# Kernel tuning notes

Hardware: AMD Instinct MI355X
Metric: run time of the kernel (lower is better)

## Reference

```python
import jax, jax.numpy as jnp
from jax import lax
import numpy as np


D_MODEL = 1024
BATCH = 8
SEQ = 8192
DEPTH = 1
DEC_BATCH = 8
DEC_SEQ = 2048

GRID_W = 64
PLE_DIM = 256
POOL_WIDTH = 1024
POOL_GROUPS = 4
POOL_GROUP_WIDTH = POOL_WIDTH // POOL_GROUPS
POOL_WINDOWS = (2, 4, 8, 16)
N_Q_HEADS = 16
N_KV_HEADS = 4
HEADS_PER_KV = N_Q_HEADS // N_KV_HEADS
HEAD_DIM = 64
Q_WIDTH = N_Q_HEADS * HEAD_DIM
KV_WIDTH = N_KV_HEADS * HEAD_DIM
ROPE_AXIS_DIM = HEAD_DIM // 2
ROPE_BASE = 10000.0
Q_BLOCK = 128
EPS = 1e-6
IN_SPLITS = (POOL_WIDTH, POOL_WIDTH, Q_WIDTH, KV_WIDTH, KV_WIDTH, Q_WIDTH, D_MODEL, D_MODEL)
IN_WIDTH = sum(IN_SPLITS)
SPLIT_POINTS = tuple(int(v) for v in np.cumsum(IN_SPLITS)[:-1])


def rms_norm(x, g):
    xf = x.astype(jnp.float32)
    y = xf * lax.rsqrt(jnp.mean(xf * xf, axis=-1, keepdims=True) + EPS)
    return (y * g.astype(jnp.float32)).astype(x.dtype)


def rope_1d(x, pos):
    dim = x.shape[-1]
    freqs = ROPE_BASE ** (-jnp.arange(0, dim, 2, dtype=jnp.float32) / dim)
    ang = pos[:, None] * freqs[None, :]
    cos = jnp.cos(ang)[None, :, None, :]
    sin = jnp.sin(ang)[None, :, None, :]
    xf = x.astype(jnp.float32)
    x1, x2 = xf[..., : dim // 2], xf[..., dim // 2:]
    out = jnp.concatenate([x1 * cos - x2 * sin, x2 * cos + x1 * sin], axis=-1)
    return out.astype(x.dtype)


def axial_rope(x, pos_row, pos_col):
    return jnp.concatenate([rope_1d(x[..., :ROPE_AXIS_DIM], pos_row),
                            rope_1d(x[..., ROPE_AXIS_DIM:], pos_col)], axis=-1)


def pool_mixer(u, pool_w, pool_scale):
    B, T, _ = u.shape
    uf = u.astype(jnp.float32)
    c = jnp.concatenate([jnp.zeros((B, 1, POOL_WIDTH), jnp.float32), jnp.cumsum(uf, axis=1)], axis=1)
    t = jnp.arange(T)
    groups = []
    for gi, w in enumerate(POOL_WINDOWS):
        sl = slice(gi * POOL_GROUP_WIDTH, (gi + 1) * POOL_GROUP_WIDTH)
        lo = jnp.clip(t - w // 2, 0, T)
        hi = jnp.clip(t + w - w // 2, 0, T)
        cnt = (hi - lo).astype(jnp.float32)
        cg = c[:, :, sl]
        mean = (cg[:, hi] - cg[:, lo]) / cnt[None, :, None]
        groups.append(mean - uf[..., sl])
    pooled = jnp.stack(groups, axis=2).astype(u.dtype)
    mixed = jnp.einsum('btgc,gcd->btgd', pooled, pool_w).reshape(B, T, POOL_WIDTH)
    return mixed * pool_scale


def block_attention(q, k, v):
    B, T, _, _ = q.shape
    n_blk = T // Q_BLOCK
    scale = HEAD_DIM ** -0.5
    qb = q.reshape(B, n_blk, Q_BLOCK, N_KV_HEADS, HEADS_PER_KV, HEAD_DIM)
    qb = jnp.moveaxis(qb, 1, 0)

    def one_block(qi):
        s = jnp.einsum('bqkgd,bskd->bkgqs', qi, k, preferred_element_type=jnp.float32) * scale
        p = jax.nn.softmax(s, axis=-1)
        return jnp.einsum('bkgqs,bskd->bqkgd', p.astype(v.dtype), v)

    o = lax.map(one_block, qb)
    return jnp.moveaxis(o, 0, 1).reshape(B, T, Q_WIDTH)


def encoder_layer(x, p_i, norm_pre, w_in, pool_w, pool_scale, w_branch_a, q_norm, k_norm,
                  w_branch_b, w_out, norm_post, ple_norm, w_ple_gate, w_ple_in):
    B, T, _ = x.shape
    rows = T // GRID_W
    pos_row = jnp.repeat(jnp.arange(rows, dtype=jnp.float32), GRID_W)
    pos_col = jnp.tile(jnp.arange(GRID_W, dtype=jnp.float32), rows)

    h = rms_norm(x, norm_pre)
    u = h @ w_in
    ua, za, q, k, v, zb, ma, mb = jnp.split(u, SPLIT_POINTS, axis=-1)

    a = pool_mixer(ua, pool_w, pool_scale) * jax.nn.silu(za)
    a = a @ w_branch_a

    q = rms_norm(q.reshape(B, T, N_Q_HEADS, HEAD_DIM), q_norm)
    k = rms_norm(k.reshape(B, T, N_KV_HEADS, HEAD_DIM), k_norm)
    v = v.reshape(B, T, N_KV_HEADS, HEAD_DIM)
    q = axial_rope(q, pos_row, pos_col)
    k = axial_rope(k, pos_row, pos_col)
    b = block_attention(q, k, v) * jax.nn.silu(zb)
    b = b @ w_branch_b

    merged = jax.nn.sigmoid(ma) * a + jax.nn.sigmoid(mb) * b
    x = x + rms_norm(merged @ w_out, norm_post)

    gate = jax.nn.sigmoid(rms_norm(x, ple_norm) @ w_ple_gate)
    return x + gate * (p_i @ w_ple_in)


def trunk(x, p, norm_pre, w_in, pool_w, pool_scale, w_branch_a, q_norm, k_norm,
          w_branch_b, w_out, norm_post, ple_norm, w_ple_gate, w_ple_in):
    for i in range(DEPTH):
        x = encoder_layer(x, p[i], norm_pre[i], w_in[i], pool_w[i], pool_scale[i], w_branch_a[i],
                          q_norm[i], k_norm[i], w_branch_b[i], w_out[i], norm_post[i],
                          ple_norm[i], w_ple_gate[i], w_ple_in[i])
    return x


def setup_inputs(seed: int = 0) -> dict:
    key = jax.random.key(seed)
    ks = jax.random.split(key, 20)
    f32 = jnp.float32

    def nrm(k, shape, scale=1.0):
        return jax.random.normal(k, shape, f32) * scale

    return {
        'x_prompt': nrm(ks[0], (BATCH, SEQ, D_MODEL)),
        'x_sample': nrm(ks[1], (DEC_BATCH, DEC_SEQ, D_MODEL)),
        'p_prompt': nrm(ks[2], (DEPTH, BATCH, SEQ, PLE_DIM)),
        'p_sample': nrm(ks[3], (DEPTH, DEC_BATCH, DEC_SEQ, PLE_DIM)),
        'norm_pre': 1.0 + nrm(ks[4], (DEPTH, D_MODEL), 0.05),
        'w_in': nrm(ks[5], (DEPTH, D_MODEL, IN_WIDTH), D_MODEL ** -0.5),
        'pool_w': nrm(ks[6], (DEPTH, POOL_GROUPS, POOL_GROUP_WIDTH, POOL_GROUP_WIDTH), POOL_GROUP_WIDTH ** -0.5),
        'pool_scale': 1.0 + nrm(ks[7], (DEPTH, POOL_WIDTH), 0.05),
        'w_branch_a': nrm(ks[8], (DEPTH, POOL_WIDTH, D_MODEL), POOL_WIDTH ** -0.5),
        'q_norm': 1.0 + nrm(ks[9], (DEPTH, HEAD_DIM), 0.05),
        'k_norm': 1.0 + nrm(ks[10], (DEPTH, HEAD_DIM), 0.05),
        'w_branch_b': nrm(ks[11], (DEPTH, Q_WIDTH, D_MODEL), Q_WIDTH ** -0.5),
        'w_out': nrm(ks[12], (DEPTH, D_MODEL, D_MODEL), D_MODEL ** -0.5),
        'norm_post': 1.0 + nrm(ks[13], (DEPTH, D_MODEL), 0.05),
        'ple_norm': 1.0 + nrm(ks[14], (DEPTH, D_MODEL), 0.05),
        'w_ple_gate': nrm(ks[15], (DEPTH, D_MODEL, D_MODEL), D_MODEL ** -0.5),
        'w_ple_in': nrm(ks[16], (DEPTH, PLE_DIM, D_MODEL), PLE_DIM ** -0.5),
    }


def reference(x_prompt, x_sample, p_prompt, p_sample, norm_pre, w_in, pool_w, pool_scale, w_branch_a,
              q_norm, k_norm, w_branch_b, w_out, norm_post, ple_norm, w_ple_gate, w_ple_in):
    y_prompt = trunk(x_prompt, p_prompt, norm_pre, w_in, pool_w, pool_scale, w_branch_a, q_norm, k_norm,
                     w_branch_b, w_out, norm_post, ple_norm, w_ple_gate, w_ple_in)
    y_sample = trunk(x_sample, p_sample, norm_pre, w_in, pool_w, pool_scale, w_branch_a, q_norm, k_norm,
                     w_branch_b, w_out, norm_post, ple_norm, w_ple_gate, w_ple_in)
    return (y_prompt, y_sample)
```

## Files before the change

kernel.hip:

```cpp
#include <hip/hip_runtime.h>
#include <hip/hip_cooperative_groups.h>
#include <hip/hip_bf16.h>
#include <cstdio>
#include <cstdint>
#include <cmath>
namespace cg = cooperative_groups;

namespace pg8 {
#define PG8_LAS __attribute__((address_space(3)))
typedef unsigned short bf16_t;
typedef short bf16x8 __attribute__((ext_vector_type(8)));
typedef float f32x4 __attribute__((ext_vector_type(4)));
typedef unsigned u32x4 __attribute__((ext_vector_type(4)));
constexpr int BM = 256, BK = 64, HALF = 128, HTB = HALF * BK * 2  , STAGE_BYTES = 8 * HTB, NXCD = 8, WGM = 8;

__host__ __device__ __forceinline__ int lds_byte(int r, int c) { const int st = (r >> 4) * 2 + (c >> 5), rr = r & 15, cc = c & 31, ob = rr * 64 + cc * 2; return st * 1024 + (ob ^ (((ob >> 9) & 1) << 5)); }
__host__ __device__ __forceinline__ void stage_rc(int b, int& R, int& C) { const int st = b / 1024, sb = b % 1024, swz = sb ^ (((sb >> 9) & 1) << 5); R = (st >> 1) * 16 + swz / 64; C = (st & 1) * 32 + (swz % 64) / 2; }
__host__ __device__ __forceinline__ int perm32(int rho) { const int n = rho >> 4, i = rho & 15; return 8 * (i >> 2) + 4 * n + (i & 3); }

struct Unit { int pm, pn; };
struct Gemm { const bf16_t* A; const bf16_t* A2; const bf16_t* Bt; int lda, ldb, K, K1; size_t a_pn_off; };

struct StaticOrder {
    int nM, nN, nwg, G, c;
// ... 12 lines not shown
__device__ __forceinline__ float bf_lo(unsigned w) { return __uint_as_float(w << 16); }
__device__ __forceinline__ float bf_hi(unsigned w) { return __uint_as_float(w & 0xffff0000u); }
__device__ __forceinline__ float fsigmoid(float x) { return __builtin_amdgcn_rcpf(1.0f + __builtin_amdgcn_exp2f(-1.4426950408889634f * x)); }
__device__ __forceinline__ float fsilu(float x) { return x * fsigmoid(x); }
__device__ __forceinline__ u32x4 pack8(const f32x4& v0, const f32x4& v1) { u32x4 w; w.x = cvt_pk_bf16(v0[0], v0[1]); w.y = cvt_pk_bf16(v0[2], v0[3]); w.z = cvt_pk_bf16(v1[0], v1[1]); w.w = cvt_pk_bf16(v1[2], v1[3]); return w; }
__device__ __forceinline__ void unpack8(const u32x4& w, f32x4& v0, f32x4& v1) { v0 = (f32x4){bf_lo(w.x), bf_hi(w.x), bf_lo(w.y), bf_hi(w.y)}; v1 = (f32x4){bf_lo(w.z), bf_hi(w.z), bf_lo(w.w), bf_hi(w.w)}; }

struct EpiIn {
    static constexpr bool PERM = true, AFTER_DRAIN = false, MID = false;
    bf16_t *ua, *sza, *q, *k, *v, *szb, *ma, *mb;
    __device__ __forceinline__ void operator()(const f32x4 (&acc)[2][2][4][2], const Unit& u, int wr, int wc, int fr, int fq) const {
        const int pn = u.pn; bf16_t* base; int ldc = 1024, ct; bool act = false;
        if (pn < 4) { base = ua; ct = pn; }
        else if (pn < 8) { base = sza; ct = pn - 4; act = true; }
        else if (pn < 12) { base = q; ct = pn - 8; }
        else if (pn == 12) { base = k; ct = 0; ldc = 256; }
        else if (pn == 13) { base = v; ct = 0; ldc = 256; }
        else if (pn < 18) { base = szb; ct = pn - 14; act = true; }
        else if (pn < 22) { base = ma; ct = pn - 18; }
        else { base = mb; ct = pn - 22; }
        int row0 = u.pm * BM + wr * 64 + fr, col0 = ct * BM + wc * 32 + 8 * fq; asm volatile("" : "+v"(row0), "+v"(col0));
#pragma unroll
        for (int ai = 0; ai < 2; ++ai)
#pragma unroll
            for (int m = 0; m < 4; ++m) { bf16_t* rowp = base + (size_t)(row0 + ai * HALF + m * 16) * ldc + col0;
#pragma unroll
                for (int bj = 0; bj < 2; ++bj) { f32x4 v0 = acc[ai][bj][m][0], v1 = acc[ai][bj][m][1];
                    if (act) {
#pragma unroll
                        for (int e = 0; e < 4; ++e) { v0[e] = fsilu(v0[e]); v1[e] = fsilu(v1[e]); } }
                    *(u32x4*)(rowp + bj * HALF) = pack8(v0, v1); } }
    }
};
struct EpiPlain {
    static constexpr bool PERM = true, AFTER_DRAIN = false, MID = false;
    bf16_t* O; int ldc;
    __device__ __forceinline__ void operator()(const f32x4 (&acc)[2][2][4][2], const Unit& u, int wr, int wc, int fr, int fq) const {
        int row0 = u.pm * BM + wr * 64 + fr, col0 = u.pn * BM + wc * 32 + 8 * fq; asm volatile("" : "+v"(row0), "+v"(col0));
#pragma unroll
        for (int ai = 0; ai < 2; ++ai)
#pragma unroll
            for (int m = 0; m < 4; ++m) { bf16_t* rowp = O + (size_t)(row0 + ai * HALF + m * 16) * ldc + col0;
#pragma unroll
                for (int bj = 0; bj < 2; ++bj) *(u32x4*)(rowp + bj * HALF) = pack8(acc[ai][bj][m][0], acc[ai][bj][m][1]); }
    }
};
struct EpiMerge {
    static constexpr bool PERM = true, AFTER_DRAIN = false, MID = true;
    bf16_t* O; const bf16_t* ma; const bf16_t* mb;
    __device__ __forceinline__ void mid(f32x4 (&acc)[2][2][4][2], const Unit& u, int wr, int wc, int fr, int fq) const {
        int row0 = u.pm * BM + wr * 64 + fr, col0 = u.pn * BM + wc * 32 + 8 * fq;
        asm volatile("" : "+v"(row0), "+v"(col0));
#pragma unroll
        for (int ai = 0; ai < 2; ++ai)
#pragma unroll
            for (int m = 0; m < 4; ++m) { const size_t off = (size_t)(row0 + ai * HALF + m * 16) * 1024 + col0;
#pragma unroll
                for (int bj = 0; bj < 2; ++bj) { const u32x4 aw = *(const u32x4*)(ma + off + bj * HALF), bw = *(const u32x4*)(mb + off + bj * HALF);
                    f32x4 a0, a1, b0, b1; unpack8(aw, a0, a1); unpack8(bw, b0, b1);
#pragma unroll
                    for (int e = 0; e < 4; ++e) {
                        const float ea0 = __builtin_amdgcn_exp2f(-1.4426950408889634f * a0[e]), ea1 = __builtin_amdgcn_exp2f(-1.4426950408889634f * a1[e]);
                        const float eb0 = __builtin_amdgcn_exp2f(-1.4426950408889634f * fmaxf(b0[e], -60.f)), eb1 = __builtin_amdgcn_exp2f(-1.4426950408889634f * fmaxf(b1[e], -60.f));
                        acc[ai][bj][m][0][e] *= (1.0f + eb0) * __builtin_amdgcn_rcpf(1.0f + ea0);
                        acc[ai][bj][m][1][e] *= (1.0f + eb1) * __builtin_amdgcn_rcpf(1.0f + ea1); } }
                asm volatile("" : "+v"(acc[ai][0][m][0]), "+v"(acc[ai][0][m][1]), "+v"(acc[ai][1][m][0]), "+v"(acc[ai][1][m][1]) :: "memory"); }
    }
    __device__ __forceinline__ void operator()(const f32x4 (&acc)[2][2][4][2], const Unit& u, int wr, int wc, int fr, int fq) const {
        int row0 = u.pm * BM + wr * 64 + fr, col0 = u.pn * BM + wc * 32 + 8 * fq; asm volatile("" : "+v"(row0), "+v"(col0));
#pragma unroll
        for (int ai = 0; ai < 2; ++ai)
#pragma unroll
            for (int m = 0; m < 4; ++m) { const size_t off = (size_t)(row0 + ai * HALF + m * 16) * 1024 + col0;
#pragma unroll
                for (int bj = 0; bj < 2; ++bj) { const u32x4 bw = *(const u32x4*)(mb + off + bj * HALF); f32x4 b0, b1; unpack8(bw, b0, b1); f32x4 v0 = acc[ai][bj][m][0], v1 = acc[ai][bj][m][1];
#pragma unroll
                    for (int e = 0; e < 4; ++e) { v0[e] *= fsigmoid(fmaxf(b0[e], -60.f)); v1[e] *= fsigmoid(fmaxf(b1[e], -60.f)); }
                    *(u32x4*)(O + off + bj * HALF) = pack8(v0, v1); } }
    }
};
struct EpiFinal {
    static constexpr bool PERM = true, AFTER_DRAIN = false, MID = false;
    float* out; const bf16_t* pe;
    __device__ __forceinline__ void operator()(const f32x4 (&acc)[2][2][4][2], const Unit& u, int wr, int wc, int fr, int fq) const {
        int row0 = u.pm * BM + wr * 64 + fr, col0 = u.pn * BM + wc * 32 + 8 * fq; asm volatile("" : "+v"(row0), "+v"(col0));
#pragma unroll
        for (int ai = 0; ai < 2; ++ai)
#pragma unroll
            for (int m = 0; m < 4; ++m) { const size_t off = (size_t)(row0 + ai * HALF + m * 16) * 1024 + col0;
#pragma unroll
                for (int bj = 0; bj < 2; ++bj) { const u32x4 pw = *(const u32x4*)(pe + off + bj * HALF); f32x4 p0, p1; unpack8(pw, p0, p1);
                    float* op = out + off + bj * HALF; const f32x4 x0 = *(const f32x4*)op, x1 = *(const f32x4*)(op + 4);
                    f32x4 g0 = acc[ai][bj][m][0], g1 = acc[ai][bj][m][1];
#pragma unroll
                    for (int e = 0; e < 4; ++e) { g0[e] = x0[e] + fsigmoid(g0[e]) * p0[e]; g1[e] = x1[e] + fsigmoid(g1[e]) * p1[e]; }
                    *(f32x4*)op = g0; *(f32x4*)(op + 4) = g1; } }
    }
};

struct DupOrder {
    StaticOrder S; int dup;
    __device__ void init(int M_, int N_, int G_, int c_, int dup_) { S.init(M_, N_, G_, c_); dup = dup_; }
    __device__ bool next(int i, Unit& u) const { if (dup > 1) { const int rounds = S.nwg / S.G; if (i >= dup * rounds) return false; i %= rounds; } return S.next(i, u); }
    __device__ __forceinline__ void a_ready(const Unit&) const {}
    __device__ __forceinline__ void done(const Unit&) const {}
};
template <class Epi, class Sched, bool ALIGN_EPI = false, bool SP2 = false>
__device__ __forceinline__ void gemm_phase(PG8_LAS unsigned char* lds, const Gemm g, const Sched& S, const Epi& E) {
    const int tid = threadIdx.x, wid = __builtin_amdgcn_readfirstlane(tid >> 6), lane = tid & 63, wr = wid >> 2, wc = wid & 3, fr = lane & 15, fq = lane >> 4;
    const int nt = g.K / BK, nth = g.K1 / BK;
    unsigned voffA[2], voffB[2];
#pragma unroll
    for (int i = 0; i < 2; ++i) { int R, C; stage_rc(tid * 16 + i * 8192, R, C); const int Rb = Epi::PERM ? ((R & ~31) + perm32(R & 31)) : R;
        voffA[i] = (unsigned)(R * g.lda + C) * 2u; voffB[i] = (unsigned)(Rb * g.ldb + C) * 2u; }
    const size_t kstep = (size_t)(BK * 2);
    const size_t hstepA = (size_t)HALF * g.lda * 2, hstepB = (size_t)HALF * g.ldb * 2;
    const size_t tstepA = 2 * hstepA, tstepB = 2 * hstepB;
    const unsigned ldsw = (unsigned)wid * 1024u;
    const int aoff = lds_byte(wr * 64 + fr, fq * 8), boff = lds_byte(wc * 32 + fr, fq * 8);
#define PG8_SA(b, h) (((b) * 2 + (h)) * HTB)
#define PG8_SB(b, h) ((4 + (b) * 2 + (h)) * HTB)
#define PG8_STAGE(bufoff, gbase, voff) do { _Pragma("unroll") for (int _i = 0; _i < 2; ++_i) \
        __builtin_amdgcn_global_load_lds((const unsigned*)((const char*)(gbase) + (voff)[_i]), (PG8_LAS unsigned*)(lds + (bufoff) + ldsw + _i * 8192), 16, 0, 0); } while (0)
#define PG8_LDA(dst, b, h) do { _Pragma("unroll") for (int m = 0; m < 4; ++m) _Pragma("unroll") for (int k = 0; k < 2; ++k) dst[m][k] = *(const PG8_LAS bf16x8*)(lds + PG8_SA(b, h) + aoff + m * 2048 + k * 1024); } while (0)
#define PG8_LDB(dst, b, h) do { _Pragma("unroll") for (int n = 0; n < 2; ++n) _Pragma("unroll") for (int k = 0; k < 2; ++k) dst[n][k] = *(const PG8_LAS bf16x8*)(lds + PG8_SB(b, h) + boff + n * 2048 + k * 1024); } while (0)
#define PG8_MMA(ai, bj, At, Bt) do { __builtin_amdgcn_s_setprio(1); _Pragma("unroll") for (int m = 0; m < 4; ++m) _Pragma("unroll") for (int n = 0; n < 2; ++n) _Pragma("unroll") for (int k = 0; k < 2; ++k) \
        acc[ai][bj][m][n] = __builtin_amdgcn_mfma_f32_16x16x32_bf16(Bt[n][k], At[m][k], acc[ai][bj][m][n], 0, 0, 0); __builtin_amdgcn_s_setprio(0); } while (0)
#define PG8_WAIT_V(n) asm volatile("s_waitcnt vmcnt(" #n ")" ::: "memory")
#define PG8_WAIT_L(n) asm volatile("s_waitcnt lgkmcnt(" #n ")" ::: "memory")
#define PG8_BAR __builtin_amdgcn_s_barrier()
#define PG8_SCHED __builtin_amdgcn_sched_barrier(0)
    Unit cur, nxt; int ui = 0;
    if (!S.next(0, cur)) return;
    f32x4 acc[2][2][4][2];
#pragma unroll
    for (int a = 0; a < 2; ++a)
#pragma unroll
        for (int b = 0; b < 2; ++b)
#pragma unroll
            for (int m = 0; m < 4; ++m)
#pragma unroll
                for (int n = 0; n < 2; ++n) acc[a][b][m][n] = (f32x4){0.f, 0.f, 0.f, 0.f};
    bf16x8 At[4][2], B0[2][2], B1[2][2];
    const char* cA = (const char*)g.A + (size_t)cur.pm * tstepA + (size_t)cur.pn * g.a_pn_off; const char* cA2 = (const char*)g.A2 + (size_t)cur.pm * tstepA; const char* cB = (const char*)g.Bt + (size_t)cur.pn * tstepB;
    S.a_ready(cur);
    if constexpr (SP2) {
        PG8_STAGE(PG8_SB(0, 0), cB, voffB); PG8_STAGE(PG8_SB(0, 1), cB + hstepB, voffB); PG8_STAGE(PG8_SA(0, 0), cA, voffA); PG8_STAGE(PG8_SA(0, 1), cA + hstepA, voffA);
        if (wr == 1) PG8_BAR;
        PG8_WAIT_V(2); PG8_BAR;
        PG8_STAGE(PG8_SB(1, 0), cB + kstep, voffB); PG8_STAGE(PG8_SA(1, 0), cA + kstep, voffA); PG8_STAGE(PG8_SB(1, 1), cB + hstepB + kstep, voffB);
        PG8_WAIT_V(6); PG8_BAR;
    } else {
// ... 280 lines not shown
    SBAR(); pv(o,vb0+sl_cur,PAF(0),PAF(1),PAF(2),PAF(3)); }
  #undef PKW
  #undef PAF
  #undef VFR
  #undef PIN
  #undef MX3
  #undef GAPA
  #undef GAPB
  #undef EX
  #undef VRD
  #undef KRD
  #undef STEP
  #undef ENDW
  {auto rr=__builtin_amdgcn_permlane32_swap(__float_as_uint(l_reg),__float_as_uint(l_reg),false,false);l_reg=__uint_as_float(rr[0])+__uint_as_float(rr[1]);}
  if(hi==0)wsf[32+r32]=l_reg;asm volatile("s_waitcnt lgkmcnt(0)":::"memory");
  float rli[16];
  #pragma unroll
  for(int r=0;r<16;++r)rli[r]=__builtin_amdgcn_rcpf(wsf[32+crow(r,hi)]);
  bf16*Ow=O+(qrow0+wid*QBLK)*QP+h*D; const bf16*Gw=Gt+(qrow0+wid*QBLK)*QP+h*D;
  { bf16*stg=(bf16*)(shm+LDS_OST)+wid*2048;
    #pragma unroll
    for(int r=0;r<16;++r){const int orow=crow(r,hi);
      #pragma unroll
      for(int d0=0;d0<2;++d0)stg[orow*64+d0*32+r32]=__float2bfloat16(o[d0][r]*rli[r]);}
    asm volatile("s_waitcnt lgkmcnt(0)":::"memory");
    #pragma unroll
    for(int i=0;i<4;++i){const int row=i*8+(lane>>3),ch=lane&7; const u32x4 v=*(const u32x4*)(stg+row*64+ch*8); const u32x4 gv=*(const u32x4*)(Gw+(long)row*QP+ch*8); ATTN_STORE16(Ow+(long)row*QP+ch*8,mulgate(v,gv));} }
  asm volatile("s_waitcnt lgkmcnt(0)\n\ts_barrier":::"memory");
  #undef DMA_K
  #undef DMA_V
  #undef CMASK
  #undef START
  #undef RESC
  #undef ROT
}
constexpr int ATTN_LDS_BYTES=LDS_BYTES;
#undef SBAR
#undef WAIT_BAR
}

constexpr int NWAVES = 8;
constexpr int D = 1024, TP = 8192, TS = 2048, NB = 8;
constexpr int MP = NB * TP, MS = NB * TS, M = MP + MS;
constexpr int INW = 6656, PLE = 256;
constexpr float EPS = 1e-6f;
#ifndef MK_N_LAUNCHES
#define MK_N_LAUNCHES 1
#endif
constexpr int N_LAUNCHES = MK_N_LAUNCHES;
constexpr int N_PHASES = 8;

constexpr size_t MiB = 1u << 20;
constexpr size_t WS_CTL = 0, CTL_ZERO_BYTES = 64 * 1024;
constexpr size_t WS_WIN = 2 * MiB;
constexpr size_t WS_WAB = 16 * MiB;
constexpr size_t WS_WO = 20 * MiB;
constexpr size_t WS_WG = 22 * MiB;
constexpr size_t WS_WPLE = 24 * MiB;
constexpr size_t WS_PBF = 26 * MiB;
constexpr size_t WS_RA = 80 * MiB;
constexpr size_t WS_RB = 240 * MiB;
constexpr size_t WS_RC = 400 * MiB;
constexpr size_t WS_RD = 560 * MiB;
constexpr size_t WS_RE = 720 * MiB;
constexpr size_t WS_RK = 880 * MiB;
constexpr size_t WS_RV = 920 * MiB;
constexpr size_t WS_END = 960 * MiB;

constexpr int RING_BYTES = 131072;
constexpr int LDS_BYTES = 147456;
constexpr int MISC_OFF = LDS_BYTES - 256;

#define GAS __attribute__((address_space(1)))
#define LAS __attribute__((address_space(3)))
typedef unsigned short bf16;
typedef unsigned v4u __attribute__((ext_vector_type(4)));
typedef unsigned v2u __attribute__((ext_vector_type(2)));
typedef float f32x4 __attribute__((ext_vector_type(4)));
#define LDS_WAIT() asm volatile("s_waitcnt lgkmcnt(0)" ::: "memory")
#define VM_WAIT() asm volatile("s_waitcnt vmcnt(0)" ::: "memory")
__device__ __forceinline__ unsigned pk2(float lo, float hi) { return pg8::cvt_pk_bf16(lo, hi); }
__device__ __forceinline__ float blo(unsigned w) { return __uint_as_float(w << 16); }
__device__ __forceinline__ float bhi(unsigned w) { return __uint_as_float(w & 0xffff0000u); }

#define XB_TMO      128
#define XB_XCNT(j)  (256  + 64 * (j))
#define XB_XSUB(j)  (1280 + 64 * (j))
#define XB_XGEN(j)  (2304 + 64 * (j))
#define XB_TOP      3328
#define XB_TOPGEN   3392
#define XCD_BAR_WORDS 3456
#define XB_SPIN_CAP (1u << 18)

__device__ __forceinline__ unsigned xb_ld(unsigned* p)              { return __hip_atomic_load(p, __ATOMIC_RELAXED, __HIP_MEMORY_SCOPE_AGENT); }
__device__ __forceinline__ unsigned xb_add(unsigned* p, unsigned v) { return __hip_atomic_fetch_add(p, v, __ATOMIC_RELAXED, __HIP_MEMORY_SCOPE_AGENT); }
__device__ __forceinline__ unsigned xb_xcc_id() { return (unsigned)__builtin_amdgcn_s_getreg((3 << 11) | 20) & 0xFu; }
#define XB_SPIN(cond, bar) do { unsigned _sp = 0; while (cond) { __builtin_amdgcn_s_sleep(1); \
    if ((++_sp & 255u) == 0u) { if (xb_ld(&(bar)[XB_TMO])) break; if (_sp > XB_SPIN_CAP) { atomicAdd(&(bar)[XB_TMO], 1u); break; } } } } while (0)

struct XcdBarrier {
    unsigned* bar; unsigned x;
    volatile LAS unsigned* st;
};

__device__ __forceinline__ XcdBarrier xcd_barrier_post(unsigned* bar, volatile LAS unsigned* st) {
    XcdBarrier b; b.bar = bar; b.x = xb_xcc_id(); b.st = st;
// ... 3 lines not shown
__device__ __forceinline__ void xcd_barrier_complete(unsigned* bar, unsigned x, unsigned& nloc, unsigned& nx) {
    const unsigned G = gridDim.x * gridDim.y * gridDim.z;
    unsigned sum, cnt, mine, sp = 0u;
    for (;;) {
        sum = 0u; cnt = 0u; mine = 0u;
#pragma unroll
        for (unsigned j = 0; j < 16; ++j) { const unsigned c = xb_ld(&bar[XB_XCNT(j)]); sum += c; cnt += (c > 0u) ? 1u : 0u; mine = (j == x) ? c : mine; }
        if (sum == G) break;
        __builtin_amdgcn_s_sleep(1);
        if ((++sp & 255u) == 0u) { if (xb_ld(&bar[XB_TMO])) break; if (sp > XB_SPIN_CAP) { atomicAdd(&bar[XB_TMO], 1u); break; } }
    }
    nloc = mine > 0u ? mine : 1u; nx = cnt > 0u ? cnt : 1u;
}

__device__ __forceinline__ void xcd_barrier(const XcdBarrier& b) {
    asm volatile("s_waitcnt vmcnt(0)" ::: "memory");
    __syncthreads();
    if (threadIdx.x == 0) {
        unsigned* bar = b.bar;
        __builtin_amdgcn_s_waitcnt(0);
        unsigned nloc = b.st[0], nx = b.st[1];
        if (nloc == 0u) { xcd_barrier_complete(bar, b.x, nloc, nx); b.st[0] = nloc; b.st[1] = nx; }
        const unsigned old = xb_add(&bar[XB_XSUB(b.x)], 1u);
        const unsigned gen = old / nloc;
        if (old + 1u == (gen + 1u) * nloc) {
            __builtin_amdgcn_fence(__ATOMIC_RELEASE, "agent");
            asm volatile("s_waitcnt vmcnt(0)" ::: "memory");
            const unsigned og = xb_add(&bar[XB_TOP], 1u);
            const unsigned tg = og / nx;
            if (og + 1u == (tg + 1u) * nx) xb_add(&bar[XB_TOPGEN], 1u);
            else XB_SPIN(xb_ld(&bar[XB_TOPGEN]) == tg, bar);
            __builtin_amdgcn_fence(__ATOMIC_ACQUIRE, "agent");
            xb_add(&bar[XB_XGEN(b.x)], 1u);
            asm volatile("s_waitcnt vmcnt(0)" ::: "memory");
        } else {
            XB_SPIN(xb_ld(&bar[XB_XGEN(b.x)]) == gen, bar);
            __builtin_amdgcn_fence(__ATOMIC_ACQUIRE, "agent");
            asm volatile("s_waitcnt vmcnt(0)" ::: "memory");
        }
    }
    __syncthreads();
}

struct Args {
    const float *x_p, *x_s, *p_p, *p_s, *norm_pre, *w_in, *pool_w, *pool_scale, *w_a, *q_norm, *k_norm, *w_b, *w_out, *norm_post, *ple_norm, *w_gate, *w_ple;
    float* out; unsigned char* ws; int ph_lo, ph_hi;
};

__device__ __forceinline__ float wave_sum(float v) {
#pragma unroll
    for (int o = 1; o < 64; o <<= 1) v += __shfl_xor(v, o);
    return v;
}
__device__ __forceinline__ void p0_transpose_item(const float* W, int K, int N, bf16* WT, int row_off, int ldt, int koff, LAS float* scr, int item, int lane) {
    const int nblk = N / 32, kb = item / nblk, nb = item % nblk, k0 = 64 * kb, n0 = 32 * nb;
#pragma unroll 8
    for (int i = 0; i < 32; ++i) { const int kk = 2 * i + (lane >> 5); scr[kk * 33 + (lane & 31)] = W[(size_t)(k0 + kk) * N + n0 + (lane & 31)]; }
    LDS_WAIT(); asm volatile("" ::: "memory");
    const int c = lane & 7;
#pragma unroll
    for (int j = 0; j < 4; ++j) { const int n = (lane >> 3) + 8 * j; const LAS float* s = scr + (8 * c) * 33 + n;
        v4u o; o.x = pk2(s[0 * 33], s[1 * 33]); o.y = pk2(s[2 * 33], s[3 * 33]); o.z = pk2(s[4 * 33], s[5 * 33]); o.w = pk2(s[6 * 33], s[7 * 33]);
        *(GAS v4u*)(WT + (size_t)(row_off + n0 + n) * ldt + koff + k0 + 8 * c) = o; }
    LDS_WAIT(); asm volatile("" ::: "memory");
}
__device__ __forceinline__ const float* xrow_ptr(const Args& a, int m) { return m < MP ? a.x_p + (size_t)m * D : a.x_s + (size_t)(m - MP) * D; }

__device__ __forceinline__ void phase0(const Args& a, LAS unsigned char* lds, int vcu, int G) {
    int tid = threadIdx.x; asm volatile("" : "+v"(tid));
    const int lane = tid & 63, wave = __builtin_amdgcn_readfirstlane(tid >> 6);
    LAS float* scr = (LAS float*)(lds + wave * 16384);
    const int gw = vcu * NWAVES + wave, NGW = G * NWAVES;
    unsigned char* ws = a.ws;
    {
        LAS float* At = (LAS float*)lds; LAS float* Bt = (LAS float*)(lds + 64 * 257 * 4 + 64);
        bf16* WT = (bf16*)(ws + WS_WIN);
        for (int tile = vcu; tile < 256; tile += G) {
            const int kb = tile >> 4, g = (tile >> 2) & 3, db = tile & 3, k0 = 64 * kb, d0 = 64 * db;
#pragma unroll
            for (int i = 0; i < 8; ++i) { const int row = (tid >> 6) + 8 * i, c4 = tid & 63;
                const f32x4 v = *(const GAS f32x4*)(a.w_in + (size_t)(k0 + row) * INW + g * 256 + 4 * c4);
                LAS float* d = At + row * 257 + 4 * c4; d[0] = v.x; d[1] = v.y; d[2] = v.z; d[3] = v.w; }
#pragma unroll
            for (int i = 0; i < 8; ++i) { const int c = (tid >> 4) + 32 * i, c4 = tid & 15;
                *(LAS f32x4*)(Bt + c * 64 + 4 * c4) = *(const GAS f32x4*)(a.pool_w + (size_t)g * 65536 + (size_t)c * 256 + d0 + 4 * c4); }
            __syncthreads();
            float acc[8];
#pragma unroll
            for (int j = 0; j < 8; ++j) acc[j] = 0.f;
#pragma unroll 4
            for (int c = 0; c < 256; ++c) { const float av = At[lane * 257 + c]; const f32x4 b0 = *(const LAS f32x4*)(Bt + c * 64 + wave * 8), b1 = *(const LAS f32x4*)(Bt + c * 64 + wave * 8 + 4);
                acc[0] += av * b0.x; acc[1] += av * b0.y; acc[2] += av * b0.z; acc[3] += av * b0.w; acc[4] += av * b1.x; acc[5] += av * b1.y; acc[6] += av * b1.z; acc[7] += av * b1.w; }
#pragma unroll
            for (int j = 0; j < 8; ++j) WT[(size_t)(g * 256 + d0 + wave * 8 + j) * D + k0 + lane] = (bf16)(pk2(acc[j], 0.f) & 0xffffu);
            __syncthreads();
        }
    }
    constexpr int I_IN = (D / 64) * ((INW - 1024) / 32), I_SQ = (D / 64) * (D / 32), I_PLE = (PLE / 64) * (D / 32);
    constexpr int NITEMS = I_IN + 4 * I_SQ + I_PLE;
    for (int it = gw; it < NITEMS; it += NGW) {
        int r = it;
        if (r < I_IN) { const int kb = r / 176, nb = 32 + r % 176; p0_transpose_item(a.w_in, D, INW, (bf16*)(ws + WS_WIN), 0, D, 0, scr, kb * (INW / 32) + nb, lane); continue; } r -= I_IN;
        if (r < I_SQ) { p0_transpose_item(a.w_a, D, D, (bf16*)(ws + WS_WAB), 0, 2048, 0, scr, r, lane); continue; } r -= I_SQ;
        if (r < I_SQ) { p0_transpose_item(a.w_b, D, D, (bf16*)(ws + WS_WAB), 0, 2048, 1024, scr, r, lane); continue; } r -= I_SQ;
        if (r < I_SQ) { p0_transpose_item(a.w_out, D, D, (bf16*)(ws + WS_WO), 0, D, 0, scr, r, lane); continue; } r -= I_SQ;
        if (r < I_SQ) { p0_transpose_item(a.w_gate, D, D, (bf16*)(ws + WS_WG), 0, D, 0, scr, r, lane); continue; } r -= I_SQ;
        p0_transpose_item(a.w_ple, PLE, D, (bf16*)(ws + WS_WPLE), 0, PLE, 0, scr, r, lane);
    }
    f32x4 gpre[4];
#pragma unroll
    for (int j = 0; j < 4; ++j) gpre[j] = ((const GAS f32x4*)a.norm_pre)[lane + 64 * j];
    bf16* H = (bf16*)(ws + WS_RA); bf16* PB = (bf16*)(ws + WS_PBF);
    for (int m = gw; m < M; m += NGW) {
        const GAS f32x4* xr = (const GAS f32x4*)xrow_ptr(a, m) + lane;
        f32x4 v[4]; float s = 0.f;
#pragma unroll
        for (int j = 0; j < 4; ++j) { v[j] = xr[64 * j]; s += (v[j].x * v[j].x + v[j].y * v[j].y) + (v[j].z * v[j].z + v[j].w * v[j].w); }
        const float rstd = 1.0f / sqrtf(wave_sum(s) * (1.f / D) + EPS);
        GAS v2u* o8 = (GAS v2u*)(H + (size_t)m * D) + lane;
#pragma unroll
        for (int j = 0; j < 4; ++j) { const f32x4 y = v[j] * rstd * gpre[j]; o8[64 * j] = (v2u){pk2(y.x, y.y), pk2(y.z, y.w)}; }
        const float* prow = m < MP ? a.p_p + (size_t)m * PLE : a.p_s + (size_t)(m - MP) * PLE;
        const f32x4 pv = ((const GAS f32x4*)prow)[lane];
        ((GAS v2u*)(PB + (size_t)m * PLE))[lane] = (v2u){pk2(pv.x, pv.y), pk2(pv.z, pv.w)};
    }
}

__device__ __forceinline__ void normrope16(bf16* ptr, int t, int qd, const float* gain, float scale) {
    const v4u w0 = ((const GAS v4u*)ptr)[0], w1 = ((const GAS v4u*)ptr)[1];
    float av[16];
    av[0] = blo(w0.x); av[1] = bhi(w0.x); av[2] = blo(w0.y); av[3] = bhi(w0.y); av[4] = blo(w0.z); av[5] = bhi(w0.z); av[6] = blo(w0.w); av[7] = bhi(w0.w);
    av[8] = blo(w1.x); av[9] = bhi(w1.x); av[10] = blo(w1.y); av[11] = bhi(w1.y); av[12] = blo(w1.z); av[13] = bhi(w1.z); av[14] = blo(w1.w); av[15] = bhi(w1.w);
    float ss = 0.f;
#pragma unroll
    for (int i = 0; i < 16; ++i) ss += av[i] * av[i];
    ss += __shfl_xor(ss, 1); ss += __shfl_xor(ss, 2);
    const float rstd = 1.0f / sqrtf(ss * (1.f / 64.f) + EPS);
    const float pos = (qd < 2) ? (float)(t >> 6) : (float)(t & 63);
    const float sgn = (qd & 1) ? 1.f : -1.f;
    float o[16];
#pragma unroll
    for (int i4 = 0; i4 < 4; ++i4) { const f32x4 g = ((const GAS f32x4*)(gain + qd * 16))[i4];
        av[4 * i4 + 0] *= rstd * g.x; av[4 * i4 + 1] *= rstd * g.y; av[4 * i4 + 2] *= rstd * g.z; av[4 * i4 + 3] *= rstd * g.w; }
#pragma unroll
    for (int i = 0; i < 16; ++i) {
        const float pr = __shfl_xor(av[i], 1);
        const float freq = __builtin_amdgcn_exp2f(-(float)i * 0.83048202372184058696f);
        float rev = pos * freq * 0.15915494309189533577f; rev = __builtin_amdgcn_fractf(rev);
        const float sn = __builtin_amdgcn_sinf(rev), cs = __builtin_amdgcn_cosf(rev);
        o[i] = (av[i] * cs + sgn * pr * sn) * scale;
    }
    v4u r0, r1;
    r0.x = pk2(o[0], o[1]); r0.y = pk2(o[2], o[3]); r0.z = pk2(o[4], o[5]); r0.w = pk2(o[6], o[7]);
    r1.x = pk2(o[8], o[9]); r1.y = pk2(o[10], o[11]); r1.z = pk2(o[12], o[13]); r1.w = pk2(o[14], o[15]);
    ((GAS v4u*)ptr)[0] = r0; ((GAS v4u*)ptr)[1] = r1;
}
__device__ __forceinline__ int tok_of_row(int m) { return m < MP ? (m & (TP - 1)) : (m & (TS - 1)); }
__device__ __forceinline__ void phase2(const Args& a, int vcu, int G) {
    int tid = threadIdx.x; asm volatile("" : "+v"(tid));
    const int lane = tid & 63, wave = __builtin_amdgcn_readfirstlane(tid >> 6);
    bf16* K = (bf16*)(a.ws + WS_RK);
    const int gw = vcu * NWAVES + wave, NGW = G * NWAVES;
    for (int m4 = gw; m4 < M / 4; m4 += NGW) { const int m = m4 * 4 + (lane >> 4); normrope16(K + (size_t)m * 256 + (lane & 15) * 16, tok_of_row(m), lane & 3, a.k_norm, 1.0f); }
}
template <int W> __device__ __forceinline__ void pool_item(const bf16* Z, const bf16* SZA, bf16* AO, const float* pscale, int g, int rb, int cc, int rsub) {
    const f32x4 ps0 = *(const GAS f32x4*)(pscale + g * 256 + cc * 8), ps1 = *(const GAS f32x4*)(pscale + g * 256 + cc * 8 + 4);
    constexpr int half = W / 2;
#pragma unroll 1
    for (int rr = 0; rr < 4; ++rr) {
        const int m = rb * 64 + rr * 16 + rsub;
        const int T = m < MP ? TP : TS, s0 = m < MP ? (m & ~(TP - 1)) : (m & ~(TS - 1)), t = m - s0;
        const bf16* colp = Z + (size_t)s0 * D + g * 256 + cc * 8;
        v4u wv[W];
#pragma unroll
        for (int i = 0; i < W; ++i) { const int sidx = t - half + i; const int sc = min(max(sidx, 0), T - 1); wv[i] = *(const GAS v4u*)(colp + (size_t)sc * D); }
        const v4u gz = *(const GAS v4u*)(SZA + (size_t)m * D + g * 256 + cc * 8);
        float acc[8];
#pragma unroll
        for (int e = 0; e < 8; ++e) acc[e] = 0.f;
#pragma unroll
        for (int i = 0; i < W; ++i) { const int sidx = t - half + i; const float wgt = (sidx >= 0 && sidx < T) ? 1.f : 0.f; const v4u w = wv[i];
            acc[0] += wgt * blo(w.x); acc[1] += wgt * bhi(w.x); acc[2] += wgt * blo(w.y); acc[3] += wgt * bhi(w.y); acc[4] += wgt * blo(w.z); acc[5] += wgt * bhi(w.z); acc[6] += wgt * blo(w.w); acc[7] += wgt * bhi(w.w); }
        const v4u own = wv[half];
        const int lo = max(t - half, 0), hi = min(t + half, T);
        const float inv = 1.0f / (float)(hi - lo);
        v4u o; o.x = pk2((acc[0] * inv - blo(own.x)) * ps0.x * blo(gz.x), (acc[1] * inv - bhi(own.x)) * ps0.y * bhi(gz.x));
        o.y = pk2((acc[2] * inv - blo(own.y)) * ps0.z * blo(gz.y), (acc[3] * inv - bhi(own.y)) * ps0.w * bhi(gz.y));
        o.z = pk2((acc[4] * inv - blo(own.z)) * ps1.x * blo(gz.z), (acc[5] * inv - bhi(own.z)) * ps1.y * bhi(gz.z));
        o.w = pk2((acc[6] * inv - blo(own.w)) * ps1.z * blo(gz.w), (acc[7] * inv - bhi(own.w)) * ps1.w * bhi(gz.w));
        *(GAS v4u*)(AO + (size_t)m * D + g * 256 + cc * 8) = o;
    }
}
__device__ __forceinline__ void pool_tail(const Args& a, int vcu, int G) {
    int tid = threadIdx.x; asm volatile("" : "+v"(tid));
    unsigned char* ws = a.ws;
    const bf16* Z = (const bf16*)(ws + WS_RB); const bf16* SZA = (const bf16*)(ws + WS_RC); bf16* AO = (bf16*)(ws + WS_RA);
    const int cc = tid & 31, rsub = tid >> 5;
    for (int it = vcu; it < (M / 64) * 4; it += G) {
        const int g = it & 3, rb = it >> 2;
        if (g == 0) pool_item<2>(Z, SZA, AO, a.pool_scale, g, rb, cc, rsub);
        else if (g == 1) pool_item<4>(Z, SZA, AO, a.pool_scale, g, rb, cc, rsub);
        else if (g == 2) pool_item<8>(Z, SZA, AO, a.pool_scale, g, rb, cc, rsub);
        else pool_item<16>(Z, SZA, AO, a.pool_scale, g, rb, cc, rsub);
    }
}

__device__ __forceinline__ void phase6(const Args& a, int vcu, int G) {
    int tid = threadIdx.x; asm volatile("" : "+v"(tid));
    const int lane = tid & 63, wave = __builtin_amdgcn_readfirstlane(tid >> 6);
    unsigned char* ws = a.ws;
    const bf16* Y = (const bf16*)(ws + WS_RA); bf16* H2 = (bf16*)(ws + WS_RB);
    const int gw = vcu * NWAVES + wave, NGW = G * NWAVES;
    f32x4 gpost[4], gple[4];
#pragma unroll
    for (int j = 0; j < 4; ++j) { gpost[j] = ((const GAS f32x4*)a.norm_post)[lane + 64 * j]; gple[j] = ((const GAS f32x4*)a.ple_norm)[lane + 64 * j]; }
    for (int m = gw; m < M; m += NGW) {
        const GAS f32x4* xr = (const GAS f32x4*)xrow_ptr(a, m) + lane;
        const GAS v2u* yr = (const GAS v2u*)(Y + (size_t)m * D) + lane;
        f32x4 xv[4], yv[4]; float s = 0.f;
#pragma unroll
        for (int j = 0; j < 4; ++j) { xv[j] = xr[64 * j]; const v2u w = yr[64 * j]; yv[j] = (f32x4){blo(w.x), bhi(w.x), blo(w.y), bhi(w.y)};
            s += (yv[j].x * yv[j].x + yv[j].y * yv[j].y) + (yv[j].z * yv[j].z + yv[j].w * yv[j].w); }
        const float rstd = 1.0f / sqrtf(wave_sum(s) * (1.f / D) + EPS);
        float s2 = 0.f;
        GAS f32x4* orow = (GAS f32x4*)(a.out + (size_t)m * D) + lane;
#pragma unroll
        for (int j = 0; j < 4; ++j) { xv[j] = xv[j] + yv[j] * rstd * gpost[j]; orow[64 * j] = xv[j];
            s2 += (xv[j].x * xv[j].x + xv[j].y * xv[j].y) + (xv[j].z * xv[j].z + xv[j].w * xv[j].w); }
        const float rstd2 = 1.0f / sqrtf(wave_sum(s2) * (1.f / D) + EPS);
        GAS v2u* o8 = (GAS v2u*)(H2 + (size_t)m * D) + lane;
#pragma unroll
        for (int j = 0; j < 4; ++j) { const f32x4 y = xv[j] * rstd2 * gple[j]; o8[64 * j] = (v2u){pk2(y.x, y.y), pk2(y.z, y.w)}; }
    }
}

__device__ __forceinline__ bool attn_next(int i, int vcu, int G, long& qrow0, long& kvrow0, int& NT, int& h) {
    int samp, b, qb;
    if (G == 256) {
        if (i >= 20) return false;
        const int x = vcu >> 5, j = vcu & 31; b = x;
        if (i < 16) { samp = 0; h = (i >> 2) * 4 + (i & 3); qb = j; }
        else { samp = 1; h = (i - 16) * 4 + (j >> 3); qb = j & 7; }
    } else {
        const int uid = vcu + i * G; if (uid >= 5120) return false;
        if (uid < 4096) { samp = 0; b = uid >> 9; h = (uid >> 5) & 15; qb = uid & 31; }
        else { const int r = uid - 4096; samp = 1; b = r >> 7; h = (r >> 3) & 15; qb = r & 7; }
    }
    if (!samp) { kvrow0 = (long)b * TP; NT = TP / 64; } else { kvrow0 = (long)MP + (long)b * TS; NT = TS / 64; }
    qrow0 = kvrow0 + qb * 256;
    return true;
}

__global__ void __launch_bounds__(NWAVES * 64, 2) fwd_megakernel(Args args) {
    extern __shared__ __attribute__((aligned(16))) unsigned char lds_raw[];
    LAS unsigned char* lds = (LAS unsigned char*)lds_raw;
    const int G = gridDim.x; const int bx = blockIdx.x; const int vcu = (G % 8 == 0) ? (bx % 8) * (G / 8) + bx / 8 : bx;
    cg::grid_group grid = cg::this_grid();
    unsigned char* ws = args.ws;
    const int lo = args.ph_lo, hi = args.ph_hi;
#ifndef PH_MASK
#define PH_MASK 0xFF
#endif
#define IN(k) ((((PH_MASK) >> (k)) & 1) && lo <= (k) && (k) < hi)
#ifndef DUP_MASK
#define DUP_MASK 0
#endif
#define REPS(k) ((((DUP_MASK) >> (k)) & 1) ? 2 : 1)
#define SEAM(k) do { if (IN(k) && IN((k) + 1)) { if ((k) == 0) { VM_WAIT(); grid.sync(); VM_WAIT(); } else { xcd_barrier(bar); } } } while (0)
    volatile LAS unsigned* MISC = (volatile LAS unsigned*)(lds + MISC_OFF);
    if (threadIdx.x < 32) MISC[threadIdx.x] = 0u;
    __syncthreads();
    XcdBarrier bar = xcd_barrier_post((unsigned*)(ws + WS_CTL), MISC);
    bf16* RA = (bf16*)(ws + WS_RA); bf16* RB = (bf16*)(ws + WS_RB); bf16* RC = (bf16*)(ws + WS_RC); bf16* RD = (bf16*)(ws + WS_RD); bf16* RE = (bf16*)(ws + WS_RE);
    bf16* RK = (bf16*)(ws + WS_RK); bf16* RV = (bf16*)(ws + WS_RV);
    bf16* MA = (bf16*)args.out; bf16* MB = (bf16*)args.out + (size_t)M * D;

    if (IN(0)) { for (int rep = 0; rep < REPS(0); ++rep) phase0(args, lds, vcu, G); }
    SEAM(0);
    if (IN(1)) for (int rep = 0; rep < REPS(1); ++rep) {
        pg8::Gemm g{RA, RA, (const bf16*)(ws + WS_WIN), D, D, D, D, 0};
        pg8::StaticOrder S; S.init(M, INW, G, bx);
        pg8::EpiIn E{RB, RC, RD, RK, RV, RE, MA, MB};
        pg8::gemm_phase<pg8::EpiIn, pg8::StaticOrder, true, true>(lds, g, S, E);
    }
    SEAM(1);
    if (IN(2)) { phase2(args, vcu, G); }
    SEAM(2);
    if (IN(3)) {
        long qrow0, kvrow0; int NT, h;
        for (int rep = 0; rep < REPS(3); ++rep)
        for (int i = 0; attn_next(i, vcu, G, qrow0, kvrow0, NT, h); ++i)
            attn_body::attn_unit<8>(qrow0, kvrow0, NT, h, (const attn_body::bf16*)RD, (const attn_body::bf16*)RK, (const attn_body::bf16*)RV, (attn_body::bf16*)((REPS(3) == 2 && rep == 0) ? RB : RD), (const attn_body::bf16*)RE, args.q_norm, (char*)lds_raw);
        for (int rep = 0; rep < REPS(8); ++rep) pool_tail(args, vcu, G);
    }
    SEAM(3);
    if (IN(4)) {
        pg8::Gemm g{RA, RD, (const bf16*)(ws + WS_WAB), D, 2048, 2048, 1024, 0};
        pg8::DupOrder S; S.init(M, D, G, bx, REPS(4));
        pg8::EpiMerge E{RC, MA, MB};
        pg8::gemm_phase<pg8::EpiMerge, pg8::DupOrder, true, true>(lds, g, S, E);
    }
    SEAM(4);
    if (IN(5)) {
        { pg8::Gemm g{RC, RC, (const bf16*)(ws + WS_WO), D, D, D, D, 0};
          pg8::DupOrder S; S.init(M, D, G, bx, REPS(5));
          pg8::EpiPlain E{RA, D};
          pg8::gemm_phase<pg8::EpiPlain, pg8::DupOrder, true, true>(lds, g, S, E); }
        { pg8::Gemm g{(const bf16*)(ws + WS_PBF), (const bf16*)(ws + WS_PBF), (const bf16*)(ws + WS_WPLE), PLE, PLE, PLE, PLE, 0};
          pg8::DupOrder S; S.init(M, D, G, bx, REPS(9));
          pg8::EpiPlain E{RD, D};
          pg8::gemm_phase<pg8::EpiPlain, pg8::DupOrder, true, true>(lds, g, S, E); }
    }
    SEAM(5);
    if (IN(6)) { for (int rep = 0; rep < REPS(6); ++rep) phase6(args, vcu, G); }
    SEAM(6);
    if (IN(7)) {
        pg8::Gemm g{RB, RB, (const bf16*)(ws + WS_WG), D, D, D, D, 0};
        pg8::StaticOrder S; S.init(M, D, G, bx);
        pg8::EpiFinal E{args.out, RD};
        pg8::gemm_phase<pg8::EpiFinal, pg8::StaticOrder, true, true>(lds, g, S, E);
    }
#undef IN
#undef SEAM
}

extern "C" void kernel_launch(void* const* d_in, const int* in_sizes, int n_in, void* d_out, int out_size, void* d_ws, size_t ws_size, hipStream_t stream) {
    static int grid = 0;
    if (grid == 0) {
        if (n_in != 17 || in_sizes[0] != MP * D || in_sizes[1] != MS * D || out_size != M * D || ws_size < WS_END) {
            fprintf(stderr, "kernel_launch: unexpected shapes (n_in %d, in0 %d, out %d, ws %zu); nothing launched\n", n_in, n_in > 0 ? in_sizes[0] : -1, out_size, ws_size); grid = -1; return; }
        int dev = 0, cus = 0, per_cu = 0;
        if (hipGetDevice(&dev) != hipSuccess || hipDeviceGetAttribute(&cus, hipDeviceAttributeMultiprocessorCount, dev) != hipSuccess) { fprintf(stderr, "kernel_launch: device query failed\n"); grid = -1; return; }
        if (hipFuncSetAttribute((const void*)fwd_megakernel, hipFuncAttributeMaxDynamicSharedMemorySize, LDS_BYTES) != hipSuccess) { fprintf(stderr, "kernel_launch: hipFuncSetAttribute failed\n"); grid = -1; return; }
        if (hipOccupancyMaxActiveBlocksPerMultiprocessor(&per_cu, (const void*)fwd_megakernel, NWAVES * 64, LDS_BYTES) != hipSuccess || per_cu < 1) { fprintf(stderr, "kernel_launch: occupancy query says %d\n", per_cu); per_cu = 1; }
        (void)hipGetLastError();
        grid = cus * 1;
        (void)per_cu;
    }
    if (grid < 0) return;
    if (hipMemsetAsync((char*)d_ws + WS_CTL, 0, CTL_ZERO_BYTES, stream) != hipSuccess) { fprintf(stderr, "kernel_launch: memset of control words failed\n"); return; }
    Args a{};
    a.x_p = (const float*)d_in[0]; a.x_s = (const float*)d_in[1]; a.p_p = (const float*)d_in[2]; a.p_s = (const float*)d_in[3]; a.norm_pre = (const float*)d_in[4];
    a.w_in = (const float*)d_in[5]; a.pool_w = (const float*)d_in[6]; a.pool_scale = (const float*)d_in[7]; a.w_a = (const float*)d_in[8]; a.q_norm = (const float*)d_in[9];
    a.k_norm = (const float*)d_in[10]; a.w_b = (const float*)d_in[11]; a.w_out = (const float*)d_in[12]; a.norm_post = (const float*)d_in[13]; a.ple_norm = (const float*)d_in[14];
    a.w_gate = (const float*)d_in[15]; a.w_ple = (const float*)d_in[16];
    a.out = (float*)d_out; a.ws = (unsigned char*)d_ws;
    if (N_LAUNCHES == 1) {
        a.ph_lo = 0; a.ph_hi = N_PHASES;
        void* kargs[] = {&a};
        hipError_t e = hipLaunchCooperativeKernel((const void*)fwd_megakernel, dim3(grid), dim3(NWAVES * 64), kargs, LDS_BYTES, stream);
        if (e != hipSuccess) fprintf(stderr, "kernel_launch: cooperative launch failed: %s (grid %d)\n", hipGetErrorString(e), grid);
    } else {
        for (int ph = 0; ph < N_PHASES; ++ph) {
            a.ph_lo = ph; a.ph_hi = ph + 1;
            hipLaunchKernelGGL(fwd_megakernel, dim3(grid), dim3(NWAVES * 64), LDS_BYTES, stream, a);
        }
    }
}
```

Baseline: 5.304 ms.

## Defer PLE RMS scaling into gate GEMM epilogue and fold norm gain into weights

The post-norm phase now writes the residual x1 once as bf16 plus a per-row rstd. It no longer writes fp32 x1 to the output and a separately normalized bf16 copy. The ple_norm gain is folded into the transposed gate weight, and the row scale is applied inside the final GEMM epilogue before the sigmoid. This cuts several bytes of global traffic per element across the two phases. In exchange, the residual added to the output is rounded to bf16, which costs precision. The merge epilogue also batches all its global loads ahead of the exp math to raise memory-level parallelism.

Measured after the change: 5.253 ms. No clear change (-1.0%).

```diff
diff --git a/kernel.hip b/kernel.hip
--- a/kernel.hip
+++ b/kernel.hip
@@ -88,19 +88,25 @@
         int row0 = u.pm * BM + wr * 64 + fr, col0 = u.pn * BM + wc * 32 + 8 * fq;
         asm volatile("" : "+v"(row0), "+v"(col0));
 #pragma unroll
-        for (int ai = 0; ai < 2; ++ai)
+        for (int ai = 0; ai < 2; ++ai) {
+            u32x4 aw[4][2], bw[4][2];
 #pragma unroll
             for (int m = 0; m < 4; ++m) { const size_t off = (size_t)(row0 + ai * HALF + m * 16) * 1024 + col0;
 #pragma unroll
-                for (int bj = 0; bj < 2; ++bj) { const u32x4 aw = *(const u32x4*)(ma + off + bj * HALF), bw = *(const u32x4*)(mb + off + bj * HALF);
-                    f32x4 a0, a1, b0, b1; unpack8(aw, a0, a1); unpack8(bw, b0, b1);
+                for (int bj = 0; bj < 2; ++bj) { aw[m][bj] = *(const u32x4*)(ma + off + bj * HALF); bw[m][bj] = *(const u32x4*)(mb + off + bj * HALF); } }
+#pragma unroll
+            for (int m = 0; m < 4; ++m)
+#pragma unroll
+                for (int bj = 0; bj < 2; ++bj) { f32x4 a0, a1, b0, b1; unpack8(aw[m][bj], a0, a1); unpack8(bw[m][bj], b0, b1);
 #pragma unroll
                     for (int e = 0; e < 4; ++e) {
                         const float ea0 = __builtin_amdgcn_exp2f(-1.4426950408889634f * a0[e]), ea1 = __builtin_amdgcn_exp2f(-1.4426950408889634f * a1[e]);
                         const float eb0 = __builtin_amdgcn_exp2f(-1.4426950408889634f * fmaxf(b0[e], -60.f)), eb1 = __builtin_amdgcn_exp2f(-1.4426950408889634f * fmaxf(b1[e], -60.f));
                         acc[ai][bj][m][0][e] *= (1.0f + eb0) * __builtin_amdgcn_rcpf(1.0f + ea0);
                         acc[ai][bj][m][1][e] *= (1.0f + eb1) * __builtin_amdgcn_rcpf(1.0f + ea1); } }
-                asm volatile("" : "+v"(acc[ai][0][m][0]), "+v"(acc[ai][0][m][1]), "+v"(acc[ai][1][m][0]), "+v"(acc[ai][1][m][1]) :: "memory"); }
+#pragma unroll
+            for (int m = 0; m < 4; ++m) asm volatile("" : "+v"(acc[ai][0][m][0]), "+v"(acc[ai][0][m][1]), "+v"(acc[ai][1][m][0]), "+v"(acc[ai][1][m][1]) :: "memory");
+        }
     }
     __device__ __forceinline__ void operator()(const f32x4 (&acc)[2][2][4][2], const Unit& u, int wr, int wc, int fr, int fq) const {
         int row0 = u.pm * BM + wr * 64 + fr, col0 = u.pn * BM + wc * 32 + 8 * fq; asm volatile("" : "+v"(row0), "+v"(col0));
@@ -117,23 +123,23 @@
 };
 struct EpiFinal {
     static constexpr bool PERM = true, AFTER_DRAIN = false, MID = false;
-    float* out; const bf16_t* pe;
+    float* out; const bf16_t* x1b; const bf16_t* pe; const float* r2;
     __device__ __forceinline__ void operator()(const f32x4 (&acc)[2][2][4][2], const Unit& u, int wr, int wc, int fr, int fq) const {
         int row0 = u.pm * BM + wr * 64 + fr, col0 = u.pn * BM + wc * 32 + 8 * fq; asm volatile("" : "+v"(row0), "+v"(col0));
 #pragma unroll
         for (int ai = 0; ai < 2; ++ai)
 #pragma unroll
-            for (int m = 0; m < 4; ++m) { const size_t off = (size_t)(row0 + ai * HALF + m * 16) * 1024 + col0;
-#pragma unroll
-                for (int bj = 0; bj < 2; ++bj) { const u32x4 pw = *(const u32x4*)(pe + off + bj * HALF); f32x4 p0, p1; unpack8(pw, p0, p1);
-                    float* op = out + off + bj * HALF; const f32x4 x0 = *(const f32x4*)op, x1 = *(const f32x4*)(op + 4);
+            for (int m = 0; m < 4; ++m) { const int row = row0 + ai * HALF + m * 16; const size_t off = (size_t)row * 1024 + col0; const float rs = r2[row];
+#pragma unroll
+                for (int bj = 0; bj < 2; ++bj) { const u32x4 pw = *(const u32x4*)(pe + off + bj * HALF), xw = *(const u32x4*)(x1b + off + bj * HALF);
+                    f32x4 p0, p1, x0, x1; unpack8(pw, p0, p1); unpack8(xw, x0, x1);
+                    float* op = out + off + bj * HALF;
                     f32x4 g0 = acc[ai][bj][m][0], g1 = acc[ai][bj][m][1];
 #pragma unroll
-                    for (int e = 0; e < 4; ++e) { g0[e] = x0[e] + fsigmoid(g0[e]) * p0[e]; g1[e] = x1[e] + fsigmoid(g1[e]) * p1[e]; }
+                    for (int e = 0; e < 4; ++e) { g0[e] = x0[e] + fsigmoid(rs * g0[e]) * p0[e]; g1[e] = x1[e] + fsigmoid(rs * g1[e]) * p1[e]; }
                     *(f32x4*)op = g0; *(f32x4*)(op + 4) = g1; } }
     }
 };
-
 struct DupOrder {
     StaticOrder S; int dup;
     __device__ void init(int M_, int N_, int G_, int c_, int dup_) { S.init(M_, N_, G_, c_); dup = dup_; }
@@ -520,6 +526,7 @@
 
 constexpr size_t MiB = 1u << 20;
 constexpr size_t WS_CTL = 0, CTL_ZERO_BYTES = 64 * 1024;
+constexpr size_t WS_R2 = 1 * MiB;
 constexpr size_t WS_WIN = 2 * MiB;
 constexpr size_t WS_WAB = 16 * MiB;
 constexpr size_t WS_WO = 20 * MiB;
@@ -629,10 +636,10 @@
     for (int o = 1; o < 64; o <<= 1) v += __shfl_xor(v, o);
     return v;
 }
-__device__ __forceinline__ void p0_transpose_item(const float* W, int K, int N, bf16* WT, int row_off, int ldt, int koff, LAS float* scr, int item, int lane) {
+__device__ __forceinline__ void p0_transpose_item(const float* W, int K, int N, bf16* WT, int row_off, int ldt, int koff, LAS float* scr, int item, int lane, const float* kscale = nullptr) {
     const int nblk = N / 32, kb = item / nblk, nb = item % nblk, k0 = 64 * kb, n0 = 32 * nb;
 #pragma unroll 8
-    for (int i = 0; i < 32; ++i) { const int kk = 2 * i + (lane >> 5); scr[kk * 33 + (lane & 31)] = W[(size_t)(k0 + kk) * N + n0 + (lane & 31)]; }
+    for (int i = 0; i < 32; ++i) { const int kk = 2 * i + (lane >> 5); float wv = W[(size_t)(k0 + kk) * N + n0 + (lane & 31)]; if (kscale) wv *= kscale[k0 + kk]; scr[kk * 33 + (lane & 31)] = wv; }
     LDS_WAIT(); asm volatile("" ::: "memory");
     const int c = lane & 7;
 #pragma unroll
@@ -681,7 +688,7 @@
         if (r < I_SQ) { p0_transpose_item(a.w_a, D, D, (bf16*)(ws + WS_WAB), 0, 2048, 0, scr, r, lane); continue; } r -= I_SQ;
         if (r < I_SQ) { p0_transpose_item(a.w_b, D, D, (bf16*)(ws + WS_WAB), 0, 2048, 1024, scr, r, lane); continue; } r -= I_SQ;
         if (r < I_SQ) { p0_transpose_item(a.w_out, D, D, (bf16*)(ws + WS_WO), 0, D, 0, scr, r, lane); continue; } r -= I_SQ;
-        if (r < I_SQ) { p0_transpose_item(a.w_gate, D, D, (bf16*)(ws + WS_WG), 0, D, 0, scr, r, lane); continue; } r -= I_SQ;
+        if (r < I_SQ) { p0_transpose_item(a.w_gate, D, D, (bf16*)(ws + WS_WG), 0, D, 0, scr, r, lane, a.ple_norm); continue; } r -= I_SQ;
         p0_transpose_item(a.w_ple, PLE, D, (bf16*)(ws + WS_WPLE), 0, PLE, 0, scr, r, lane);
     }
     f32x4 gpre[4];
@@ -786,11 +793,11 @@
     int tid = threadIdx.x; asm volatile("" : "+v"(tid));
     const int lane = tid & 63, wave = __builtin_amdgcn_readfirstlane(tid >> 6);
     unsigned char* ws = a.ws;
-    const bf16* Y = (const bf16*)(ws + WS_RA); bf16* H2 = (bf16*)(ws + WS_RB);
+    const bf16* Y = (const bf16*)(ws + WS_RA); bf16* X1 = (bf16*)(ws + WS_RB); float* R2 = (float*)(ws + WS_R2);
     const int gw = vcu * NWAVES + wave, NGW = G * NWAVES;
-    f32x4 gpost[4], gple[4];
-#pragma unroll
-    for (int j = 0; j < 4; ++j) { gpost[j] = ((const GAS f32x4*)a.norm_post)[lane + 64 * j]; gple[j] = ((const GAS f32x4*)a.ple_norm)[lane + 64 * j]; }
+    f32x4 gpost[4];
+#pragma unroll
+    for (int j = 0; j < 4; ++j) gpost[j] = ((const GAS f32x4*)a.norm_post)[lane + 64 * j];
     for (int m = gw; m < M; m += NGW) {
         const GAS f32x4* xr = (const GAS f32x4*)xrow_ptr(a, m) + lane;
         const GAS v2u* yr = (const GAS v2u*)(Y + (size_t)m * D) + lane;
@@ -800,14 +807,12 @@
             s += (yv[j].x * yv[j].x + yv[j].y * yv[j].y) + (yv[j].z * yv[j].z + yv[j].w * yv[j].w); }
         const float rstd = 1.0f / sqrtf(wave_sum(s) * (1.f / D) + EPS);
         float s2 = 0.f;
-        GAS f32x4* orow = (GAS f32x4*)(a.out + (size_t)m * D) + lane;
-#pragma unroll
-        for (int j = 0; j < 4; ++j) { xv[j] = xv[j] + yv[j] * rstd * gpost[j]; orow[64 * j] = xv[j];
+        GAS v2u* o8 = (GAS v2u*)(X1 + (size_t)m * D) + lane;
+#pragma unroll
+        for (int j = 0; j < 4; ++j) { xv[j] = xv[j] + yv[j] * rstd * gpost[j]; o8[64 * j] = (v2u){pk2(xv[j].x, xv[j].y), pk2(xv[j].z, xv[j].w)};
             s2 += (xv[j].x * xv[j].x + xv[j].y * xv[j].y) + (xv[j].z * xv[j].z + xv[j].w * xv[j].w); }
         const float rstd2 = 1.0f / sqrtf(wave_sum(s2) * (1.f / D) + EPS);
-        GAS v2u* o8 = (GAS v2u*)(H2 + (size_t)m * D) + lane;
-#pragma unroll
-        for (int j = 0; j < 4; ++j) { const f32x4 y = xv[j] * rstd2 * gple[j]; o8[64 * j] = (v2u){pk2(y.x, y.y), pk2(y.z, y.w)}; }
+        if (lane == 0) R2[m] = rstd2;
     }
 }
 
@@ -894,7 +899,7 @@
     if (IN(7)) {
         pg8::Gemm g{RB, RB, (const bf16*)(ws + WS_WG), D, D, D, D, 0};
         pg8::StaticOrder S; S.init(M, D, G, bx);
-        pg8::EpiFinal E{args.out, RD};
+        pg8::EpiFinal E{args.out, RB, RD, (const float*)(ws + WS_R2)};
         pg8::gemm_phase<pg8::EpiFinal, pg8::StaticOrder, true, true>(lds, g, S, E);
     }
 #undef IN
```
